# Performance work log

Hardware: AMD Instinct MI355X
Metric: run time of the kernel (lower is better)

## Reference

```python
"""Hybrid bidirectional encoder layer (parallel gated branches + product-key expert retrieval).

Inputs:
  x_prompt (BATCH, SEQ, D_MODEL), x_sample (DEC_BATCH, DEC_SEQ, D_MODEL), plus per-layer weights
  with a leading DEPTH axis (shared by both request groups).
Outputs:
  (y_prompt (BATCH, SEQ, D_MODEL), y_sample (DEC_BATCH, DEC_SEQ, D_MODEL)).

Per layer:
  h = RMSNorm(x); one combined projection h @ w_in -> [q | k | v | glu_a | glu_b | gates]
  branch A: Conformer conv module (GLU -> centred depthwise conv(31) -> LayerNorm -> swish -> pointwise to D_MODEL)
  branch B: dilated sliding-window attention, 3 head groups with (window, dilation) = (128,1),(512,4),(2048,16),
            partial rotary on the first quarter of each head dim; groups combined per head slot by softmax-denominator weights,
            then projected to D_MODEL
  merged = sigmoid(gate_B) * attn + sigmoid(gate_A) * conv; x = x + merged @ w_out
  x = x + PEER(RMSNorm(x))
Final RMSNorm.
"""
import jax, jax.numpy as jnp
from jax import lax
import numpy as np

D_MODEL = 1024
BATCH = 8
SEQ = 8192
DEPTH = 1
DEC_BATCH = 16
DEC_SEQ = 4096

HEAD_DIM = 64
N_GROUPS = 3
HEADS_PER_GROUP = 4
ATTN_WIDTH = N_GROUPS * HEADS_PER_GROUP * HEAD_DIM
ATTN_OUT_WIDTH = HEADS_PER_GROUP * HEAD_DIM
WINDOWS = (128, 512, 2048)
DILATIONS = (1, 4, 16)
ROT_DIM = HEAD_DIM // 4
ROPE_THETA = 500000.0
Q_BLOCK = 128
NEG_INF = -1e30
CONV_WIDTH = 512
CONV_KERNEL = 31
N_BRANCHES = 2
IN_COLS = 3 * ATTN_WIDTH + 2 * CONV_WIDTH + N_BRANCHES * D_MODEL
PEER_HEADS = 8
N_SUBKEYS = 128
N_EXPERTS = N_SUBKEYS * N_SUBKEYS
PEER_KEY_DIM = 256
PEER_TOPK = 16
TOKEN_BLOCK = 128
EPS = 1e-6


def rms_norm(x, g):
    xf = x.astype(jnp.float32)
    y = xf * lax.rsqrt(jnp.mean(xf * xf, axis=-1, keepdims=True) + EPS)
    return (y * g.astype(jnp.float32)).astype(x.dtype)


def partial_rotary(x, pos):
    half = ROT_DIM // 2
    inv = ROPE_THETA ** (-jnp.arange(half, dtype=jnp.float32) * 2.0 / ROT_DIM)
    ang = pos.astype(jnp.float32)[:, None] * inv[None, :]
    cos = jnp.cos(ang)[None, :, None, None, :]
    sin = jnp.sin(ang)[None, :, None, None, :]
    xf = x.astype(jnp.float32)
    x1 = xf[..., :half]
    x2 = xf[..., half:ROT_DIM]
    out = jnp.concatenate([x1 * cos - x2 * sin, x1 * sin + x2 * cos, xf[..., ROT_DIM:]], axis=-1)
    return out.astype(x.dtype)


def dilation_offsets():
    return np.stack([d * np.arange(-(w // (2 * d)), w // (2 * d) + 1)
                     for w, d in zip(WINDOWS, DILATIONS)]).astype(np.int32)


def dilated_attention(q, k, v):
    B, S = q.shape[0], q.shape[1]
    offs = jnp.asarray(dilation_offsets())
    scale = HEAD_DIM ** -0.5
    gather = jax.vmap(lambda t, ix: jnp.take(t, ix, axis=1), in_axes=(2, 0), out_axes=2)

    def block(i):
        start = i * Q_BLOCK
        pos = start + jnp.arange(Q_BLOCK, dtype=jnp.int32)
        idx = pos[None, :, None] + offs[:, None, :]
        valid = (idx >= 0) & (idx < S)
        idxc = jnp.clip(idx, 0, S - 1)
        qb = lax.dynamic_slice_in_dim(q, start, Q_BLOCK, axis=1)
        kb = gather(k, idxc)
        vb = gather(v, idxc)
        s = jnp.einsum('bqghd,bqgjhd->bqghj', qb, kb).astype(jnp.float32) * scale
        mask = jnp.transpose(valid, (1, 0, 2))[None, :, :, None, :]
        s = jnp.where(mask, s, NEG_INF)
        m = jnp.max(s, axis=-1, keepdims=True)
        p = jnp.exp(s - m)
        den = jnp.sum(p, axis=-1)
        o = jnp.einsum('bqghj,bqgjhd->bqghd', p.astype(vb.dtype), vb).astype(jnp.float32) / den[..., None]
        lse = m[..., 0] + jnp.log(den)
        w = jax.nn.softmax(lse, axis=2)
        out = jnp.sum(w[..., None] * o, axis=2)
        return out.astype(q.dtype)

    out = lax.map(block, jnp.arange(S // Q_BLOCK))
    return jnp.transpose(out, (1, 0, 2, 3, 4)).reshape(B, S, ATTN_OUT_WIDTH)


def conv_module(a, b, dw_w, dw_b, ln_g, ln_b, pw_w, pw_b):
    u = a * jax.nn.sigmoid(b)
    u = lax.conv_general_dilated(
        u, dw_w[:, None, :].astype(u.dtype), window_strides=(1,),
        padding=[(CONV_KERNEL // 2, CONV_KERNEL // 2)],
        dimension_numbers=('NWC', 'WIO', 'NWC'),
        feature_group_count=CONV_WIDTH) + dw_b
    uf = u.astype(jnp.float32)
    mu = jnp.mean(uf, axis=-1, keepdims=True)
    var = jnp.mean(jnp.square(uf - mu), axis=-1, keepdims=True)
    un = ((uf - mu) * lax.rsqrt(var + EPS) * ln_g.astype(jnp.float32) + ln_b.astype(jnp.float32)).astype(u.dtype)
    return jax.nn.silu(un) @ pw_w + pw_b


def peer(x, wq, keys, u, v):
    shape = x.shape
    t = x.reshape(-1, D_MODEL)
    n_blocks = t.shape[0] // TOKEN_BLOCK

    def block(xb):
        q = (xb @ wq).reshape(TOKEN_BLOCK, PEER_HEADS, 2, PEER_KEY_DIM // 2)
        s = jnp.einsum('thcd,hckd->thck', q, keys).astype(jnp.float32)
        s_top, i_top = lax.top_k(s, PEER_TOPK)
        cand = (s_top[:, :, 0, :, None] + s_top[:, :, 1, None, :]).reshape(TOKEN_BLOCK, PEER_HEADS, PEER_TOPK * PEER_TOPK)
        cand_id = (i_top[:, :, 0, :, None] * N_SUBKEYS + i_top[:, :, 1, None, :]).reshape(TOKEN_BLOCK, PEER_HEADS, PEER_TOPK * PEER_TOPK)
        best, sel = lax.top_k(cand, PEER_TOPK)
        ids = jnp.take_along_axis(cand_id, sel, axis=-1)
        g = jax.nn.softmax(best, axis=-1)
        u_sel = u[ids]
        v_sel = v[ids]
        act = jax.nn.gelu(jnp.einsum('td,thkd->thk', xb, u_sel).astype(jnp.float32), approximate=False)
        return jnp.einsum('thk,thkd->td', (g * act).astype(xb.dtype), v_sel)

    out = lax.map(block, t.reshape(n_blocks, TOKEN_BLOCK, D_MODEL))
    return out.reshape(shape)


def encoder_layer(x, norm1_g, w_in, b_gate, w_attn_up, conv_dw_w, conv_dw_b, conv_ln_g, conv_ln_b,
                  conv_pw_w, conv_pw_b, w_out, norm2_g, peer_wq, peer_keys, peer_u, peer_v):
    B, S, _ = x.shape
    h = rms_norm(x, norm1_g)
    proj = h @ w_in
    cuts = np.cumsum([ATTN_WIDTH, ATTN_WIDTH, ATTN_WIDTH, CONV_WIDTH, CONV_WIDTH]).tolist()
    q, k, vv, glu_a, glu_b, gates = jnp.split(proj, cuts, axis=-1)
    hs = (B, S, N_GROUPS, HEADS_PER_GROUP, HEAD_DIM)
    pos = jnp.arange(S, dtype=jnp.int32)
    q = partial_rotary(q.reshape(hs), pos)
    k = partial_rotary(k.reshape(hs), pos)
    attn = dilated_attention(q, k, vv.reshape(hs)) @ w_attn_up
    conv = conv_module(glu_a, glu_b, conv_dw_w, conv_dw_b, conv_ln_g, conv_ln_b, conv_pw_w, conv_pw_b)
    g = jax.nn.sigmoid((gates + b_gate).astype(jnp.float32)).astype(x.dtype).reshape(B, S, N_BRANCHES, D_MODEL)
    mixed = g[:, :, 0, :] * attn + g[:, :, 1, :] * conv
    x = x + mixed @ w_out
    x = x + peer(rms_norm(x, norm2_g), peer_wq, peer_keys, peer_u, peer_v)
    return x


def setup_inputs(seed: int = 0) -> dict:
    key = jax.random.key(seed)
    ks = jax.random.split(key, 20)
    f32 = jnp.float32
    nrm = lambda k, shape, s: jax.random.normal(k, shape, f32) * s
    L = DEPTH
    return {
        "x_prompt": nrm(ks[0], (BATCH, SEQ, D_MODEL), 1.0),
        "x_sample": nrm(ks[1], (DEC_BATCH, DEC_SEQ, D_MODEL), 1.0),
        "norm1_g": 1.0 + nrm(ks[2], (L, D_MODEL), 0.02),
        "w_in": nrm(ks[3], (L, D_MODEL, IN_COLS), D_MODEL ** -0.5),
        "b_gate": nrm(ks[4], (L, N_BRANCHES * D_MODEL), 0.02),
        "w_attn_up": nrm(ks[5], (L, ATTN_OUT_WIDTH, D_MODEL), ATTN_OUT_WIDTH ** -0.5),
        "conv_dw_w": nrm(ks[6], (L, CONV_KERNEL, CONV_WIDTH), CONV_KERNEL ** -0.5),
        "conv_dw_b": nrm(ks[7], (L, CONV_WIDTH), 0.02),
        "conv_ln_g": 1.0 + nrm(ks[8], (L, CONV_WIDTH), 0.02),
        "conv_ln_b": nrm(ks[9], (L, CONV_WIDTH), 0.02),
        "conv_pw_w": nrm(ks[10], (L, CONV_WIDTH, D_MODEL), CONV_WIDTH ** -0.5),
        "conv_pw_b": nrm(ks[11], (L, D_MODEL), 0.02),
        "w_out": nrm(ks[12], (L, D_MODEL, D_MODEL), D_MODEL ** -0.5),
        "norm2_g": 1.0 + nrm(ks[13], (L, D_MODEL), 0.02),
        "peer_wq": nrm(ks[14], (L, D_MODEL, PEER_HEADS * PEER_KEY_DIM), D_MODEL ** -0.5),
        "peer_keys": nrm(ks[15], (L, PEER_HEADS, 2, N_SUBKEYS, PEER_KEY_DIM // 2), (PEER_KEY_DIM // 2) ** -0.5),
        "peer_u": nrm(ks[16], (L, N_EXPERTS, D_MODEL), D_MODEL ** -0.5),
        "peer_v": nrm(ks[17], (L, N_EXPERTS, D_MODEL), (PEER_HEADS * PEER_TOPK) ** -0.5),
        "final_g": 1.0 + nrm(ks[18], (D_MODEL,), 0.02),
    }


def reference(x_prompt, x_sample, norm1_g, w_in, b_gate, w_attn_up, conv_dw_w, conv_dw_b, conv_ln_g,
              conv_ln_b, conv_pw_w, conv_pw_b, w_out, norm2_g, peer_wq, peer_keys, peer_u, peer_v, final_g):
    hp = x_prompt
    hsmp = x_sample
    for l in range(DEPTH):
        args = (norm1_g[l], w_in[l], b_gate[l], w_attn_up[l], conv_dw_w[l], conv_dw_b[l], conv_ln_g[l],
                conv_ln_b[l], conv_pw_w[l], conv_pw_b[l], w_out[l], norm2_g[l], peer_wq[l], peer_keys[l],
                peer_u[l], peer_v[l])
        hp = encoder_layer(hp, *args)
        hsmp = encoder_layer(hsmp, *args)
    y_prompt = rms_norm(hp, final_g)
    y_sample = rms_norm(hsmp, final_g)
    return (y_prompt, y_sample)
```

## Files before the change

### kernel.hip

```cpp
#include <hip/hip_runtime.h>
#include <hip/hip_cooperative_groups.h>
#include <cstdio>
#include <cmath>
#include <cstring>
namespace cg = cooperative_groups;

#define DI __device__ __forceinline__
typedef unsigned short bf16_t;
typedef short bf16x8 __attribute__((ext_vector_type(8)));
typedef short s16x4 __attribute__((ext_vector_type(4)));
typedef float f32x16 __attribute__((ext_vector_type(16)));
typedef __bf16 bf16v2 __attribute__((ext_vector_type(2)));
typedef float f32v2 __attribute__((ext_vector_type(2)));
typedef unsigned u32x4 __attribute__((ext_vector_type(4)));
typedef unsigned u32x2 __attribute__((ext_vector_type(2)));
#define SB_() __builtin_amdgcn_sched_barrier(0)
#define MFMA(a, b, c) __builtin_amdgcn_mfma_f32_32x32x16_bf16((a), (b), (c), 0, 0, 0)

constexpr int T_TOK = 131072;
constexpr int DM = 1024;
constexpr int NPANEL = T_TOK / 128;
constexpr int IN_COLS = 5376;
constexpr int N_EXP = 16384;

// ... 91 lines not shown
    acc[0][1] = MFMA(a0, b1, acc[0][1]);
    acc[1][0] = MFMA(a1, b0, acc[1][0]);
    acc[1][1] = MFMA(a1, b1, acc[1][1]);
  }
  __builtin_amdgcn_s_setprio(0);
}
DI void gemm_tile(const bf16_t* __restrict__ A, int lda, const bf16_t* __restrict__ B, int ldb, int K,
                  f32x16 (&acc)[2][2], char* smem) {
  const int tid = threadIdx.x, lane = tid & 63, w = tid >> 6, wm = w >> 1, wn = w & 1;
  bf16_t* sA = (bf16_t*)smem;
  bf16_t* sB = sA + 2 * 128 * LDT;
  const int r0 = tid >> 3, c0 = tid & 7;
  const bf16_t* ga = A + (size_t)r0 * lda + c0 * 8;
  const bf16_t* gb = B + (size_t)r0 * ldb + c0 * 8;
  const int aoff = (wm * 64 + (lane & 31)) * LDT + (lane >> 5) * 8;
  const int boff = (wn * 64 + (lane & 31)) * LDT + (lane >> 5) * 8;
  u32x4 ra0[4], rb0[4], ra1[4], rb1[4];
  gemm_ldg(ga, gb, lda, ldb, 0, ra0, rb0);
  gemm_ldg(ga, gb, lda, ldb, 64, ra1, rb1);
  __syncthreads();
  gemm_sts(sA, sB, r0, c0, ra0, rb0);
  __syncthreads();
  const int nk = K >> 6;
#pragma unroll 1
  for (int kt = 0; kt < nk; kt += 2) {
    if (kt + 2 < nk) gemm_ldg(ga, gb, lda, ldb, (kt + 2) * 64, ra0, rb0);
    gemm_mma(sA + aoff, sB + boff, acc);
    gemm_sts(sA + 128 * LDT, sB + 128 * LDT, r0, c0, ra1, rb1);
    __syncthreads();
    if (kt + 3 < nk) gemm_ldg(ga, gb, lda, ldb, (kt + 3) * 64, ra1, rb1);
    gemm_mma(sA + 128 * LDT + aoff, sB + 128 * LDT + boff, acc);
    if (kt + 2 < nk) gemm_sts(sA, sB, r0, c0, ra0, rb0);
    __syncthreads();
  }
}
DI void gemm_tile_s(const bf16_t* __restrict__ A, int lda, const bf16_t* __restrict__ B, int ldb, int K,
                    f32x16 (&acc)[2][2], char* smem) {
  const int tid = threadIdx.x, lane = tid & 63, w = tid >> 6, wm = w >> 1, wn = w & 1;
  bf16_t* sA = (bf16_t*)smem;
  bf16_t* sB = sA + 2 * 128 * LDT;
  const int r0 = tid >> 3, c0 = tid & 7;
  const bf16_t* ga = A + (size_t)r0 * lda + c0 * 8;
  const bf16_t* gb = B + (size_t)r0 * ldb + c0 * 8;
  const int aoff = (wm * 64 + (lane & 31)) * LDT + (lane >> 5) * 8;
  const int boff = (wn * 64 + (lane & 31)) * LDT + (lane >> 5) * 8;
  u32x4 ra[4], rb[4];
  gemm_ldg(ga, gb, lda, ldb, 0, ra, rb);
  __syncthreads();
  gemm_sts(sA, sB, r0, c0, ra, rb);
  __syncthreads();
  const int nk = K >> 6;
#pragma unroll 1
  for (int kt = 0; kt < nk; ++kt) {
    const int cur = kt & 1;
    if (kt + 1 < nk) gemm_ldg(ga, gb, lda, ldb, (kt + 1) * 64, ra, rb);
    gemm_mma(sA + cur * 128 * LDT + aoff, sB + cur * 128 * LDT + boff, acc);
    if (kt + 1 < nk) gemm_sts(sA + (cur ^ 1) * 128 * LDT, sB + (cur ^ 1) * 128 * LDT, r0, c0, ra, rb);
    __syncthreads();
  }
}
DI void zero_acc(f32x16 (&acc)[2][2]) {
#pragma unroll
  for (int a = 0; a < 2; ++a)
#pragma unroll
    for (int b = 0; b < 2; ++b)
#pragma unroll
      for (int i = 0; i < 16; ++i) acc[a][b][i] = 0.f;
}
DI void acc_to_lds(const f32x16 (&acc)[2][2], float* sC) {
  const int tid = threadIdx.x, lane = tid & 63, w = tid >> 6, wm = w >> 1, wn = w & 1, h = lane >> 5;
#pragma unroll
  for (int mi = 0; mi < 2; ++mi)
#pragma unroll
    for (int ni = 0; ni < 2; ++ni)
#pragma unroll
      for (int i = 0; i < 16; ++i)
        sC[(wm * 64 + mi * 32 + crow(i, h)) * LDC + wn * 64 + ni * 32 + (lane & 31)] = acc[mi][ni][i];
  __syncthreads();
}
DI void ld8(const float* s, float (&v)[8]) {
  float4 a = *(const float4*)s, b = *(const float4*)(s + 4);
  v[0] = a.x; v[1] = a.y; v[2] = a.z; v[3] = a.w; v[4] = b.x; v[5] = b.y; v[6] = b.z; v[7] = b.w;
}
DI u32x4 pack8(const float (&v)[8]) {
  u32x4 o;
  o.x = pack_bf16(v[0], v[1]); o.y = pack_bf16(v[2], v[3]); o.z = pack_bf16(v[4], v[5]); o.w = pack_bf16(v[6], v[7]);
  return o;
}

DI void transpose_tile(const float* __restrict__ src, int N, bf16_t* __restrict__ dst, int K, int k0, int n0,
                       bool is_win, float* sT) {
  const int tid = threadIdx.x;
  __syncthreads();
#pragma unroll 4
  for (int i = 0; i < 16; ++i) {
    int k = i * 4 + (tid >> 6), nn = tid & 63;
    int np = n0 + nn;
    int col = is_win ? win_colmap(np) : np;
    sT[k * 65 + nn] = src[(size_t)(k0 + k) * N + col];
  }
  __syncthreads();
#pragma unroll 4
  for (int i = 0; i < 16; ++i) {
    int nn = i * 4 + (tid >> 6), k = tid & 63;
    float v = sT[k * 65 + nn];
    dst[(size_t)(n0 + nn) * K + k0 + k] = (bf16_t)(pack_bf16(v, 0.f) & 0xffff);
  }
}
DI void convert_flat(const float* __restrict__ src, bf16_t* __restrict__ dst, size_t n4) {
  for (size_t i = (size_t)blockIdx.x * 256 + threadIdx.x; i < n4; i += (size_t)gridDim.x * 256) {
    float4 v = ((const float4*)src)[i];
    u32x2 o; o.x = pack_bf16(v.x, v.y); o.y = pack_bf16(v.z, v.w);
    ((u32x2*)dst)[i] = o;
  }
}
constexpr float U_SCALE = 64.0f, V_SCALE = 32.0f;
DI unsigned pk4_fp8(float a, float b, float c, float d) {
  int r = 0;
  r = __builtin_amdgcn_cvt_pk_fp8_f32(a, b, r, false);
  r = __builtin_amdgcn_cvt_pk_fp8_f32(c, d, r, true);
  return (unsigned)r;
}
DI void convert_fp8(const float* __restrict__ src, u32x4* __restrict__ dst, size_t n16, float sc) {
  for (size_t i = (size_t)blockIdx.x * 256 + threadIdx.x; i < n16; i += (size_t)gridDim.x * 256) {
    const float4* s4 = (const float4*)src + i * 4;
    float4 a = s4[0], b = s4[1], c = s4[2], d = s4[3];
    u32x4 o;
    o.x = pk4_fp8(a.x * sc, a.y * sc, a.z * sc, a.w * sc);
    o.y = pk4_fp8(b.x * sc, b.y * sc, b.z * sc, b.w * sc);
    o.z = pk4_fp8(c.x * sc, c.y * sc, c.z * sc, c.w * sc);
    o.w = pk4_fp8(d.x * sc, d.y * sc, d.z * sc, d.w * sc);
    const size_t e = i >> 6; const int c16 = (int)(i & 63);
    dst[(size_t)(c16 >> 4) * (N_EXP * 16) + e * 16 + (c16 & 15)] = o;
  }
}
DI void phase_prep(const Params& p, char* smem) {
  const int tid = threadIdx.x;
  float* sT = (float*)smem;
  for (int tile = blockIdx.x; tile < 2304; tile += gridDim.x) {
    int tl = tile;
    if (tl < 1344) { transpose_tile(p.w_in, IN_COLS, (bf16_t*)(p.ws + OFF_WIN), 1024, (tl / 84) * 64, (tl % 84) * 64, true, sT); continue; }
    tl -= 1344;
    if (tl < 512) { transpose_tile(p.peer_wq, 2048, (bf16_t*)(p.ws + OFF_WQ), 1024, (tl / 32) * 64, (tl % 32) * 64, false, sT); continue; }
    tl -= 512;
    if (tl < 256) { transpose_tile(p.w_out, 1024, (bf16_t*)(p.ws + OFF_WOUT), 1024, (tl / 16) * 64, (tl % 16) * 64, false, sT); continue; }
    tl -= 256;
    if (tl < 128) { transpose_tile(p.conv_pw_w, 1024, (bf16_t*)(p.ws + OFF_PW), 512, (tl / 16) * 64, (tl % 16) * 64, false, sT); continue; }
    tl -= 128;
    transpose_tile(p.w_attn_up, 1024, (bf16_t*)(p.ws + OFF_WUP), 256, (tl / 16) * 64, (tl % 16) * 64, false, sT);
  }
  convert_flat(p.peer_keys, (bf16_t*)(p.ws + OFF_KEYS), (size_t)16 * 128 * 128 / 4);
  convert_fp8(p.peer_u, (u32x4*)(p.ws + OFF_UB), (size_t)N_EXP * 1024 / 16, U_SCALE);
  convert_fp8(p.peer_v, (u32x4*)(p.ws + OFF_VB), (size_t)N_EXP * 1024 / 16, V_SCALE);
  float* rot = (float*)(p.ws + OFF_ROT);
  for (int i = blockIdx.x * 256 + tid; i < 8192 * 8; i += gridDim.x * 256) {
    int pos = i >> 3, j = i & 7;
    float fr = j == 0 ? p.if0 : j == 1 ? p.if1 : j == 2 ? p.if2 : j == 3 ? p.if3 : j == 4 ? p.if4 : j == 5 ? p.if5 : j == 6 ? p.if6 : p.if7;
    float ang = (float)pos * fr;
    double a = (double)ang;
    double kq = rint(a * 0.15915494309189535);
    float r = (float)(a - kq * 6.283185307179586);
    rot[pos * 16 + j] = cosf(r);
    rot[pos * 16 + 8 + j] = sinf(r);
  }
  bf16_t* H = (bf16_t*)(p.ws + OFF_H);
  const int lane = tid & 63;
  for (int t = blockIdx.x * 4 + (tid >> 6); t < T_TOK; t += gridDim.x * 4) {
    const float* xr = xrow_ptr(p, t);
    float4 v[4];
    float ss = 0.f;
#pragma unroll
    for (int i = 0; i < 4; ++i) {
      v[i] = *(const float4*)(xr + i * 256 + lane * 4);
      ss += v[i].x * v[i].x + v[i].y * v[i].y + v[i].z * v[i].z + v[i].w * v[i].w;
    }
    ss = wave_sum(ss);
    float rstd = rsqrtf(ss * (1.0f / 1024.0f) + 1e-6f);
#pragma unroll
    for (int i = 0; i < 4; ++i) {
      float4 g = *(const float4*)(p.norm1_g + i * 256 + lane * 4);
      u32x2 o;
      o.x = pack_bf16(v[i].x * rstd * g.x, v[i].y * rstd * g.y);
      o.y = pack_bf16(v[i].z * rstd * g.z, v[i].w * rstd * g.w);
      *(u32x2*)(H + (size_t)t * 1024 + i * 256 + lane * 4) = o;
    }
  }
}

DI void phase_inproj(const Params& p, char* smem) {
  const int tid = threadIdx.x;
  const bf16_t* H = (const bf16_t*)(p.ws + OFF_H);
  const bf16_t* Win = (const bf16_t*)(p.ws + OFF_WIN);
  const float* rot = (const float*)(p.ws + OFF_ROT);
  bf16_t* Q = (bf16_t*)((char*)p.out + OOFF_Q);
  bf16_t* Kb = (bf16_t*)((char*)p.out + OOFF_K);
  bf16_t* U = (bf16_t*)((char*)p.out + OOFF_U);
  bf16_t* V = (bf16_t*)(p.ws + OFF_V);
  float* sC = (float*)smem;
  const int xcd = blockIdx.x & 7, slot = blockIdx.x >> 3, nslots = gridDim.x >> 3;
  for (int g = slot; g < 128 * 26; g += nslots) {
    const int pc = g / (8 * 26), rr_ = g - pc * 8 * 26;
    const int nt = rr_ >> 3, panel = xcd * 128 + pc * 8 + (rr_ & 7);
    const bf16_t* Ap = H + (size_t)panel * 128 * 1024;
    {
      f32x16 acc[2][2];
      zero_acc(acc);
      gemm_tile(Ap, 1024, Win + (size_t)nt * 128 * 1024, 1024, 1024, acc, smem);
      float* srot = (float*)(smem + 128 * LDC * 4);
      if (nt < 12) {
        const int t0p = panel * 128;
        const int pos0 = t0p < 65536 ? (t0p & 8191) : (t0p & 4095);
        const float4* rs4 = (const float4*)(rot + pos0 * 16) + tid * 2;
        float4 r0 = rs4[0], r1 = rs4[1];
        ((float4*)srot)[tid * 2] = r0; ((float4*)srot)[tid * 2 + 1] = r1;
      }
      acc_to_lds(acc, sC);
      const int c8 = tid & 15;
#pragma unroll 2
      for (int i = 0; i < 8; ++i) {
        const int row = i * 16 + (tid >> 4);
        const int t = panel * 128 + row;
        float v[8];
        ld8(sC + row * LDC + c8 * 8, v);
        if (nt < 12) {
          const int hc = c8 & 7;
          float pv[8];
#pragma unroll
          for (int j = 0; j < 8; ++j) pv[j] = __shfl_xor(v[j], 1);
          if (hc < 2) {
            const float* cs = srot + row * 16;
#pragma unroll
            for (int j = 0; j < 8; ++j) {
              float c = cs[j], s = cs[8 + j];
              v[j] = (hc == 0) ? (v[j] * c - pv[j] * s) : (pv[j] * s + v[j] * c);
            }
          }
          if (nt < 6) {
#pragma unroll
            for (int j = 0; j < 8; ++j) v[j] *= 0.125f;
            *(u32x4*)(Q + (size_t)t * 768 + nt * 128 + c8 * 8) = pack8(v);
          } else {
            *(u32x4*)(Kb + (size_t)t * 768 + (nt - 6) * 128 + c8 * 8) = pack8(v);
          }
        } else if (nt < 18) {
          *(u32x4*)(V + (size_t)t * 768 + (nt - 12) * 128 + c8 * 8) = pack8(v);
        } else {
          if (c8 < 8) {
            float b[8];
            ld8(sC + row * LDC + 64 + c8 * 8, b);
#pragma unroll
            for (int j = 0; j < 8; ++j) v[j] = v[j] * sigmoidf_(b[j]);
            *(u32x4*)(U + (size_t)t * 512 + (nt - 18) * 64 + c8 * 8) = pack8(v);
          }
        }
      }
    }
  }
}

DI void attn_item(const Params& p, int idx, char* smem) {
  const int tid = threadIdx.x, lane = tid & 63, w = tid >> 6, h = lane >> 5, l31 = lane & 31;
  const int tb = idx / 12, head = idx % 12, g = head >> 2;
  const int log2d = g * 2;
  const int t0 = tb * 128;
  const int S = t0 < 65536 ? 8192 : 4096;
  const int seq0 = t0 & ~(S - 1);
  const int li = (t0 - seq0) >> 7;
  const int r = li & ((1 << log2d) - 1), b = li >> log2d;
  const int Sc = S >> log2d;
  const bf16_t* Q = (const bf16_t*)((const char*)p.out + OOFF_Q);
  const bf16_t* Kb = (const bf16_t*)((const char*)p.out + OOFF_K);
  const bf16_t* V = (const bf16_t*)(p.ws + OFF_V);
  bf16_t* AOP = (bf16_t*)(p.ws + OFF_AOP);
  float* LSE = (float*)(p.ws + OFF_LSE);
  bf16_t* sK = (bf16_t*)smem;
  bf16_t* sV = sK + 256 * 72;
  unsigned* sV32 = (unsigned*)sV;
  const int kc0 = b * 128 - 64;
  __syncthreads();
#pragma unroll
  for (int i = 0; i < 8; ++i) {
    int chunk = tid + 256 * i;
    int key = chunk >> 3, c = chunk & 7;
    int kc = kc0 + key;
    u32x4 val = u32x4{0u, 0u, 0u, 0u};
    if (kc >= 0 && kc < Sc) val = *(const u32x4*)(Kb + (size_t)(seq0 + r + (kc << log2d)) * 768 + head * 64 + c * 8);
    *(u32x4*)(sK + key * 72 + c * 8) = val;
  }
#pragma unroll
  for (int it = 0; it < 4; ++it) {
    int pairLow = tid & 15, dc = (tid >> 4) & 7, pairHigh = (tid >> 7) + 2 * it;
    int pair = pairHigh * 16 + pairLow;
    int kcA = kc0 + 2 * pair, kcB = kcA + 1;
    u32x4 va = u32x4{0u, 0u, 0u, 0u}, vb = u32x4{0u, 0u, 0u, 0u};
    if (kcA >= 0 && kcA < Sc) va = *(const u32x4*)(V + (size_t)(seq0 + r + (kcA << log2d)) * 768 + head * 64 + dc * 8);
    if (kcB >= 0 && kcB < Sc) vb = *(const u32x4*)(V + (size_t)(seq0 + r + (kcB << log2d)) * 768 + head * 64 + dc * 8);
    unsigned wa[4] = {va.x, va.y, va.z, va.w}, wb[4] = {vb.x, vb.y, vb.z, vb.w};
#pragma unroll
    for (int j = 0; j < 4; ++j) {
      sV32[(dc * 8 + 2 * j) * 132 + pair] = (wa[j] & 0xffffu) | (wb[j] << 16);
      sV32[(dc * 8 + 2 * j + 1) * 132 + pair] = (wa[j] >> 16) | (wb[j] & 0xffff0000u);
    }
  }
  const int qi = b * 128 + 32 * w + l31;
  const int tq = seq0 + r + (qi << log2d);
  bf16x8 qf[4];
// ... 206 lines not shown
#pragma unroll
  for (int it = 0; it < 16; ++it) {
    const unsigned m = dpp_max16(v[0]);
    if (li == it) res = m;
    const bool own = (v[0] == m);
    v[0] = own ? v[1] : v[0]; v[1] = own ? v[2] : v[1]; v[2] = own ? v[3] : v[2]; v[3] = own ? 0u : v[3];
  }
  return res;
}
DI unsigned slot_ab(int s) {
  int a, b;
  if (s < 16) { a = 0; b = s; }
  else if (s < 24) { a = 1; b = s - 16; }
  else if (s < 29) { a = 2; b = s - 24; }
  else if (s < 33) { a = 3; b = s - 29; }
  else if (s < 36) { a = 4; b = s - 33; }
  else if (s < 38) { a = 5; b = s - 36; }
  else if (s < 40) { a = 6; b = s - 38; }
  else if (s < 42) { a = 7; b = s - 40; }
  else if (s < 50) { a = s - 34; b = 0; }
  else { a = 0; b = 0; }
  return (unsigned)(a | (b << 4));
}

#define PANEL_PTRS \
  bf16_t* H = (bf16_t*)(p.ws + OFF_H); \
  const bf16_t* Win = (const bf16_t*)(p.ws + OFF_WIN); \
  const bf16_t* Wup = (const bf16_t*)(p.ws + OFF_WUP); \
  const bf16_t* Pw = (const bf16_t*)(p.ws + OFF_PW); \
  const bf16_t* Wout = (const bf16_t*)(p.ws + OFF_WOUT); \
  const bf16_t* Wq = (const bf16_t*)(p.ws + OFF_WQ); \
  const bf16_t* Keys = (const bf16_t*)(p.ws + OFF_KEYS); \
  const bf16_t* CA = (const bf16_t*)(p.ws + OFF_CA); \
  bf16_t* AOP = (bf16_t*)(p.ws + OFF_AOP); \
  const float* LSE = (const float*)(p.ws + OFF_LSE); \
  bf16_t* MIX = (bf16_t*)(p.ws + OFF_V); \
  bf16_t* QP = (bf16_t*)(p.ws + OFF_QP + (size_t)blockIdx.x * 65536); \
  unsigned* topb = (unsigned*)(p.ws + OFF_QP + (size_t)blockIdx.x * 65536 + 32768); \
  float* sC = (float*)smem; \
  (void)H; (void)Win; (void)Wup; (void)Pw; (void)Wout; (void)Wq; (void)Keys; (void)CA; (void)AOP; (void)LSE; (void)MIX; (void)QP; (void)topb; (void)sC;

DI void phase_combine(const Params& p) {
  bf16_t* AOP = (bf16_t*)(p.ws + OFF_AOP);
  const float* LSE = (const float*)(p.ws + OFF_LSE);
  for (int q = blockIdx.x * 256 + threadIdx.x; q < T_TOK * 32; q += gridDim.x * 256) {
    int t = q >> 5, c = q & 31, hh = c >> 3;
    float l0 = LSE[(size_t)t * 12 + hh], l1 = LSE[(size_t)t * 12 + 4 + hh], l2 = LSE[(size_t)t * 12 + 8 + hh];
    float m = fmaxf(l0, fmaxf(l1, l2));
    float e0 = __expf(l0 - m), e1 = __expf(l1 - m), e2 = __expf(l2 - m);
    float is = 1.0f / (e0 + e1 + e2);
    e0 *= is; e1 *= is; e2 *= is;
    bf16_t* base = AOP + (size_t)t * 768 + c * 8;
    u32x4 p0 = *(const u32x4*)base, p1 = *(const u32x4*)(base + 256), p2 = *(const u32x4*)(base + 512);
    unsigned a0[4] = {p0.x, p0.y, p0.z, p0.w}, a1[4] = {p1.x, p1.y, p1.z, p1.w}, a2[4] = {p2.x, p2.y, p2.z, p2.w};
    u32x4 o;
    unsigned ov[4];
#pragma unroll
    for (int j = 0; j < 4; ++j) {
      float lo = e0 * bf_lo(a0[j]) + e1 * bf_lo(a1[j]) + e2 * bf_lo(a2[j]);
      float hi = e0 * bf_hi(a0[j]) + e1 * bf_hi(a1[j]) + e2 * bf_hi(a2[j]);
      ov[j] = pack_bf16(lo, hi);
    }
    o.x = ov[0]; o.y = ov[1]; o.z = ov[2]; o.w = ov[3];
    *(u32x4*)base = o;
  }
}

DI void phase_mixed(const Params& p, char* smem) {
  const int tid = threadIdx.x;
  PANEL_PTRS
  const int xcd = blockIdx.x & 7, slot = blockIdx.x >> 3, nslots = gridDim.x >> 3;
  for (int g = slot; g < 128 * 8; g += nslots) {
    const int pc = g >> 6, rr_ = g & 63;
    const int nt = rr_ >> 3, panel = xcd * 128 + pc * 8 + (rr_ & 7);
    const int tbase = panel * 128;
    const bf16_t* Hp = H + (size_t)tbase * 1024;
#pragma unroll 1
    for (int pass = 0; pass < 2; ++pass) {
      const int c8 = tid & 15;
      {
        f32x16 acc[2][2];
        zero_acc(acc);
        gemm_tile(Hp, 1024, Win + (size_t)(3328 + pass * 1024 + nt * 128) * 1024, 1024, 1024, acc, smem);
        acc_to_lds(acc, sC);
        const float* bgp = p.b_gate + pass * 1024 + nt * 128 + c8 * 8;
        float4 b0 = *(const float4*)bgp, b1 = *(const float4*)(bgp + 4);
#pragma unroll 4
        for (int i = 0; i < 8; ++i) {
          int row = i * 16 + (tid >> 4);
          float v[8];
          ld8(sC + row * LDC + c8 * 8, v);
          v[0] = sigmoidf_(v[0] + b0.x); v[1] = sigmoidf_(v[1] + b0.y); v[2] = sigmoidf_(v[2] + b0.z); v[3] = sigmoidf_(v[3] + b0.w);
          v[4] = sigmoidf_(v[4] + b1.x); v[5] = sigmoidf_(v[5] + b1.y); v[6] = sigmoidf_(v[6] + b1.z); v[7] = sigmoidf_(v[7] + b1.w);
          *(u32x4*)(QP + row * 128 + c8 * 8) = pack8(v);
        }
      }
      {
        f32x16 acc[2][2];
        zero_acc(acc);
        {
          const bf16_t* A2 = pass ? CA + (size_t)tbase * 512 : AOP + (size_t)tbase * 768;
          const int lda2 = pass ? 512 : 768, K2 = pass ? 512 : 256;
          const bf16_t* B2 = pass ? Pw + (size_t)(nt * 128) * 512 : Wup + (size_t)(nt * 128) * 256;
          gemm_tile_s(A2, lda2, B2, K2, K2, acc, smem);
        }
        bf16_t* dstt = MIX + (size_t)tbase * 1024 + nt * 128;
        u32x4 gqa[8], oa[8];
#pragma unroll
        for (int i = 0; i < 8; ++i) {
          int row = i * 16 + (tid >> 4);
          gqa[i] = *(const u32x4*)(QP + row * 128 + c8 * 8);
          oa[i] = u32x4{0u, 0u, 0u, 0u};
          if (pass) oa[i] = *(const u32x4*)(dstt + (size_t)row * 1024 + c8 * 8);
        }
        SB_();
        acc_to_lds(acc, sC);
        float4 b0 = make_float4(0.f, 0.f, 0.f, 0.f), b1 = b0;
        if (pass) { const float* pbp = p.conv_pw_b + nt * 128 + c8 * 8; b0 = *(const float4*)pbp; b1 = *(const float4*)(pbp + 4); }
#pragma unroll
        for (int i = 0; i < 8; ++i) {
          int row = i * 16 + (tid >> 4);
          float v[8];
          ld8(sC + row * LDC + c8 * 8, v);
          const u32x4 gq = gqa[i];
          v[0] = (v[0] + b0.x) * bf_lo(gq.x); v[1] = (v[1] + b0.y) * bf_hi(gq.x);
          v[2] = (v[2] + b0.z) * bf_lo(gq.y); v[3] = (v[3] + b0.w) * bf_hi(gq.y);
          v[4] = (v[4] + b1.x) * bf_lo(gq.z); v[5] = (v[5] + b1.y) * bf_hi(gq.z);
          v[6] = (v[6] + b1.z) * bf_lo(gq.w); v[7] = (v[7] + b1.w) * bf_hi(gq.w);
          u32x4* dp = (u32x4*)(dstt + (size_t)row * 1024 + c8 * 8);
          {
            const u32x4 o = oa[i];
            v[0] += bf_lo(o.x); v[1] += bf_hi(o.x); v[2] += bf_lo(o.y); v[3] += bf_hi(o.y);
            v[4] += bf_lo(o.z); v[5] += bf_hi(o.z); v[6] += bf_lo(o.w); v[7] += bf_hi(o.w);
          }
          *dp = pack8(v);
        }
      }
    }
  }
}

DI void phase_x1(const Params& p, char* smem) {
  const int tid = threadIdx.x;
  PANEL_PTRS
  const int xcd = blockIdx.x & 7, slot = blockIdx.x >> 3, nslots = gridDim.x >> 3;
  for (int g = slot; g < 128 * 8; g += nslots) {
    const int pc = g >> 6, rr_ = g & 63;
    const int nt = rr_ >> 3, panel = xcd * 128 + pc * 8 + (rr_ & 7);
    const int tbase = panel * 128;
    f32x16 acc[2][2];
    zero_acc(acc);
    gemm_tile(MIX + (size_t)tbase * 1024, 1024, Wout + (size_t)(nt * 128) * 1024, 1024, 1024, acc, smem);
    const int c8 = tid & 15;
    float4 xa[8], xb[8];
#pragma unroll
    for (int i = 0; i < 8; ++i) {
      const float* xr = xrow_ptr(p, tbase + i * 16 + (tid >> 4)) + nt * 128 + c8 * 8;
      xa[i] = *(const float4*)xr; xb[i] = *(const float4*)(xr + 4);
    }
    SB_();
    acc_to_lds(acc, sC);
#pragma unroll
    for (int i = 0; i < 8; ++i) {
      int row = i * 16 + (tid >> 4);
      int t = tbase + row;
      float v[8];
      ld8(sC + row * LDC + c8 * 8, v);
      float* od = p.out + (size_t)t * 1024 + nt * 128 + c8 * 8;
      *(float4*)od = make_float4(v[0] + xa[i].x, v[1] + xa[i].y, v[2] + xa[i].z, v[3] + xa[i].w);
      *(float4*)(od + 4) = make_float4(v[4] + xb[i].x, v[5] + xb[i].y, v[6] + xb[i].z, v[7] + xb[i].w);
    }
  }
}

DI void phase_xn2(const Params& p) {
  bf16_t* H = (bf16_t*)(p.ws + OFF_H);
  const int lane = threadIdx.x & 63;
  for (int t = blockIdx.x * 4 + (threadIdx.x >> 6); t < T_TOK; t += gridDim.x * 4) {
    const float* xr = p.out + (size_t)t * 1024;
    float4 v[4];
    float ss = 0.f;
#pragma unroll
    for (int i = 0; i < 4; ++i) {
      v[i] = *(const float4*)(xr + i * 256 + lane * 4);
      ss += v[i].x * v[i].x + v[i].y * v[i].y + v[i].z * v[i].z + v[i].w * v[i].w;
    }
    ss = wave_sum(ss);
    float rstd = rsqrtf(ss * (1.0f / 1024.0f) + 1e-6f);
#pragma unroll
    for (int i = 0; i < 4; ++i) {
      float4 g = *(const float4*)(p.norm2_g + i * 256 + lane * 4);
      u32x2 o;
      o.x = pack_bf16(v[i].x * rstd * g.x, v[i].y * rstd * g.y);
      o.y = pack_bf16(v[i].z * rstd * g.z, v[i].w * rstd * g.w);
      *(u32x2*)(H + (size_t)t * 1024 + i * 256 + lane * 4) = o;
    }
  }
}

DI void phase_peerq(const Params& p, char* smem) {
  const int tid = threadIdx.x, lane = tid & 63, w = tid >> 6;
  PANEL_PTRS
  const int li16 = lane & 15, rg = lane >> 4, gbase = lane & 48;
  const unsigned pabp = slot_ab(li16 * 4) | (slot_ab(li16 * 4 + 1) << 8) | (slot_ab(li16 * 4 + 2) << 16) | (slot_ab(li16 * 4 + 3) << 24);
  const int xcd = blockIdx.x & 7, slot = blockIdx.x >> 3, nslots = gridDim.x >> 3;
  for (int g = slot; g < 128 * 8; g += nslots) {
    const int pc = g >> 6, rr_ = g & 63;
    const int hd = rr_ >> 3, panel = xcd * 128 + pc * 8 + (rr_ & 7);
    const int tbase = panel * 128;
    const bf16_t* Hp = H + (size_t)tbase * 1024;
#pragma unroll 1
    for (int c = 0; c < 2; ++c) {
      {
        f32x16 acc[2][2];
        zero_acc(acc);
        gemm_tile(Hp, 1024, Wq + (size_t)((hd * 2 + c) * 128) * 1024, 1024, 1024, acc, smem);
        acc_to_lds(acc, sC);
        store_tile_bf16(sC, QP, 128);
        __syncthreads();
      }
      {
        f32x16 acc[2][2];
        zero_acc(acc);
        gemm_tile_s(QP, 128, Keys + (size_t)(hd * 2 + c) * 128 * 128, 128, 128, acc, smem);
        acc_to_lds(acc, sC);
      }
#ifndef TOPK_REP
#define TOPK_REP 1
#endif
#pragma unroll 1
        for (int G_ = 0; G_ < 8 * TOPK_REP; ++G_) {
          const int row = w * 32 + (G_ & 7) * 4 + rg;
          unsigned k0mine = 0;
          if (c == 1) k0mine = topb[row * 16 + li16];
          unsigned v8[8];
          {
            float f[8];
            ld8(sC + row * LDC + li16 * 8, f);
#pragma unroll
            for (int q = 0; q < 8; ++q) v8[q] = (ord_key(f[q]) & ~127u) | (unsigned)(li16 * 8 + q);
          }
          const unsigned res = top16_from8(v8, li16);
          if (c == 0) {
            topb[row * 16 + li16] = res;
          } else {
            unsigned ck[4];
#pragma unroll
            for (int q = 0; q < 4; ++q) {
              const int a = (pabp >> (8 * q)) & 15, b = (pabp >> (8 * q + 4)) & 15;
              const unsigned ka = __shfl(k0mine, gbase | a), kb_ = __shfl(res, gbase | b);
              const float sum = ord_dec(ka & ~127u) + ord_dec(kb_ & ~127u);
              const int slot = li16 * 4 + q;
              ck[q] = slot < 50 ? ((ord_key(sum) & ~63u) | (unsigned)slot) : 0u;
            }
            const unsigned best = top16_from4(ck, li16);
            const int slot_b = (int)(best & 63u);
            const unsigned pk = __shfl(pabp, gbase | (slot_b >> 2));
            const unsigned ab = (pk >> (8 * (slot_b & 3))) & 255u;
            const unsigned i0 = __shfl(k0mine, gbase | (int)(ab & 15u)) & 127u;
            const unsigned i1 = __shfl(res, gbase | (int)(ab >> 4)) & 127u;
            const int id = (int)(i0 * 128u + i1);
            const float val = ord_dec(best & ~63u);
            const float top = __shfl(val, gbase);
            const float e = __expf(val - top);
            float es = e;
            es += __shfl_xor(es, 1); es += __shfl_xor(es, 2); es += __shfl_xor(es, 4); es += __shfl_xor(es, 8);
            char* rowp = (char*)(AOP + (size_t)(tbase + row) * 768);
            ((int*)(rowp + 512))[hd * 16 + li16] = id;
            ((float*)(rowp + 1024))[hd * 16 + li16] = e / es;
          }
        }
    }
  }
}

DI float gelu_exact(float x) { return 0.5f * x * (1.0f + erff(x * 0.70710678118654752f)); }
DI float dot2bf(unsigned a, unsigned b, float c) {
  return __builtin_amdgcn_fdot2_f32_bf16(__builtin_bit_cast(bf16v2, a), __builtin_bit_cast(bf16v2, b), c, false);
}
#define FMA2(a, b, c) __builtin_elementwise_fma((a), (b), (c))
#define CVT8(w, hi) __builtin_amdgcn_cvt_pk_f32_fp8((int)(w), (hi))
DI void peer_load_u(const unsigned char* UB, const int* idl, int ch, int sub, int li, u32x4 (&buf)[4][4]) {
#pragma unroll
  for (int g = 0; g < 4; ++g) {
    const int e = idl[(ch * 4 + g) * 4 + sub];
    const u32x4* urow = (const u32x4*)(UB + (size_t)e * 1024);
#pragma unroll
    for (int i = 0; i < 4; ++i) buf[g][i] = urow[i * 16 + li];
  }
}
DI void peer_comp_u(const u32x4 (&buf)[4][4], const f32v2 (&xf)[4][8], const float* gwl, float* cbuf, int ch, int sub, int li) {
  float mine = 0.f;
#pragma unroll
  for (int g = 0; g < 4; ++g) {
    f32v2 acc2 = {0.f, 0.f};
#pragma unroll
    for (int i = 0; i < 4; ++i) {
      acc2 = FMA2(CVT8(buf[g][i].x, false), xf[i][0], acc2);
      acc2 = FMA2(CVT8(buf[g][i].x, true), xf[i][1], acc2);
      acc2 = FMA2(CVT8(buf[g][i].y, false), xf[i][2], acc2);
      acc2 = FMA2(CVT8(buf[g][i].y, true), xf[i][3], acc2);
      acc2 = FMA2(CVT8(buf[g][i].z, false), xf[i][4], acc2);
      acc2 = FMA2(CVT8(buf[g][i].z, true), xf[i][5], acc2);
      acc2 = FMA2(CVT8(buf[g][i].w, false), xf[i][6], acc2);
      acc2 = FMA2(CVT8(buf[g][i].w, true), xf[i][7], acc2);
    }
    float acc = acc2.x + acc2.y;
    acc += __shfl_xor(acc, 1); acc += __shfl_xor(acc, 2); acc += __shfl_xor(acc, 4); acc += __shfl_xor(acc, 8);
    mine = (li == g) ? acc : mine;
  }
  if (li < 4) {
    const int j = (ch * 4 + li) * 4 + sub;
    cbuf[j] = gelu_exact(mine) * gwl[j] * (1.0f / V_SCALE);
  }
}
DI void peer_load_v(const unsigned char* VB, const int* idl, int ch, int lane, u32x4 (&buf)[16]) {
#pragma unroll
  for (int r = 0; r < 16; ++r) {
    const int e = idl[ch * 16 + r];
    buf[r] = ((const u32x4*)(VB + (size_t)e * 1024))[lane];
  }
}
DI void peer_comp_v(const u32x4 (&buf)[16], const float* cbuf, int ch, f32v2 (&o2)[8]) {
#pragma unroll
  for (int r = 0; r < 16; ++r) {
    const float c = cbuf[ch * 16 + r];
    const f32v2 c2 = {c, c};
    o2[0] = FMA2(c2, CVT8(buf[r].x, false), o2[0]);
    o2[1] = FMA2(c2, CVT8(buf[r].x, true), o2[1]);
    o2[2] = FMA2(c2, CVT8(buf[r].y, false), o2[2]);
    o2[3] = FMA2(c2, CVT8(buf[r].y, true), o2[3]);
    o2[4] = FMA2(c2, CVT8(buf[r].z, false), o2[4]);
    o2[5] = FMA2(c2, CVT8(buf[r].z, true), o2[5]);
    o2[6] = FMA2(c2, CVT8(buf[r].w, false), o2[6]);
    o2[7] = FMA2(c2, CVT8(buf[r].w, true), o2[7]);
  }
}
DI void wave_lds_sync() {
  __builtin_amdgcn_fence(__ATOMIC_RELEASE, "wavefront");
  __builtin_amdgcn_wave_barrier();
  __builtin_amdgcn_fence(__ATOMIC_ACQUIRE, "wavefront");
}
DI float dpp_sum16(float x) {
  x += __builtin_bit_cast(float, __builtin_amdgcn_update_dpp(0, __builtin_bit_cast(int, x), 0xB1, 0xF, 0xF, false));
  x += __builtin_bit_cast(float, __builtin_amdgcn_update_dpp(0, __builtin_bit_cast(int, x), 0x4E, 0xF, 0xF, false));
  x += __builtin_bit_cast(float, __builtin_amdgcn_update_dpp(0, __builtin_bit_cast(int, x), 0x141, 0xF, 0xF, false));
  x += __builtin_bit_cast(float, __builtin_amdgcn_update_dpp(0, __builtin_bit_cast(int, x), 0x140, 0xF, 0xF, false));
  return x;
}
#define PEER_DOT8(B, ACC) { \
    f32v2 a2_ = {0.f, 0.f}; \
    a2_ = FMA2(CVT8((B).x, false), xf[0], a2_); a2_ = FMA2(CVT8((B).x, true), xf[1], a2_); \
    a2_ = FMA2(CVT8((B).y, false), xf[2], a2_); a2_ = FMA2(CVT8((B).y, true), xf[3], a2_); \
    a2_ = FMA2(CVT8((B).z, false), xf[4], a2_); a2_ = FMA2(CVT8((B).z, true), xf[5], a2_); \
    a2_ = FMA2(CVT8((B).w, false), xf[6], a2_); a2_ = FMA2(CVT8((B).w, true), xf[7], a2_); \
    ACC = dpp_sum16(a2_.x + a2_.y); }
#define PEER_AXPY8(B, C) { \
    const f32v2 c2_ = {(C), (C)}; \
    o2[0] = FMA2(c2_, CVT8((B).x, false), o2[0]); o2[1] = FMA2(c2_, CVT8((B).x, true), o2[1]); \
    o2[2] = FMA2(c2_, CVT8((B).y, false), o2[2]); o2[3] = FMA2(c2_, CVT8((B).y, true), o2[3]); \
    o2[4] = FMA2(c2_, CVT8((B).z, false), o2[4]); o2[5] = FMA2(c2_, CVT8((B).z, true), o2[5]); \
    o2[6] = FMA2(c2_, CVT8((B).w, false), o2[6]); o2[7] = FMA2(c2_, CVT8((B).w, true), o2[7]); }
#define PEER_LD4(BUF, TAB, IDV, Q) { _Pragma("unroll") for (int g_ = 0; g_ < 4; ++g_) \
    BUF[g_] = *(const u32x4*)((TAB) + (size_t)(IDV)[((Q) * 4 + g_) * 4 + sub] * 256 + li * 16); }

DI void phase_peer_u(const Params& p, char* smem) {
  const int tid = threadIdx.x, lane = tid & 63, w = tid >> 6, sub = lane >> 4, li = lane & 15;
  const bf16_t* XN = (const bf16_t*)(p.ws + OFF_H);
  const char* AOPc = p.ws + OFF_AOP;
  int* idl = (int*)smem + w * 512;
  const int tstride = gridDim.x * 4, tfirst = __builtin_amdgcn_readfirstlane(blockIdx.x * 4 + w);
#pragma unroll 1
  for (int k = 0; k < 4; ++k) {
    const unsigned char* UBk = (const unsigned char*)(p.ws + OFF_UB) + (size_t)k * (N_EXP * 256);
    u32x4 b0[4], b1[4], b2[4], b3[4];
    u32x4 xa, xb;
    wave_lds_sync();
    {
      const int* ids = (const int*)(AOPc + (size_t)tfirst * 1536 + 512);
      const int i0 = ids[lane], i1 = ids[64 + lane];
      idl[lane] = i0; idl[64 + lane] = i1;
      const u32x4* xrow = (const u32x4*)(XN + (size_t)tfirst * 1024 + k * 256 + li * 16);
      xa = xrow[0]; xb = xrow[1];
    }
    wave_lds_sync();
    PEER_LD4(b0, UBk, idl, 0); PEER_LD4(b1, UBk, idl, 1); PEER_LD4(b2, UBk, idl, 2);
    int cur = 0;
#pragma unroll 1
    for (int t0 = tfirst; t0 < T_TOK; t0 += tstride) {
      const int t = __builtin_amdgcn_readfirstlane(t0);
      const int tn = t + tstride;
      const bool has_next = tn < T_TOK;
      const int* idc = idl + cur * 128;
      int* idn = idl + (cur ^ 1) * 128;
      const float* gw = (const float*)(AOPc + (size_t)t * 1536 + 1024);
      float* CBt = (float*)(p.ws + OFF_CB) + (size_t)t * 128;
      f32v2 xf[8];
      {
        const float sc = 1.0f / U_SCALE;
        xf[0] = f32v2{bf_lo(xa.x) * sc, bf_hi(xa.x) * sc}; xf[1] = f32v2{bf_lo(xa.y) * sc, bf_hi(xa.y) * sc};
        xf[2] = f32v2{bf_lo(xa.z) * sc, bf_hi(xa.z) * sc}; xf[3] = f32v2{bf_lo(xa.w) * sc, bf_hi(xa.w) * sc};
        xf[4] = f32v2{bf_lo(xb.x) * sc, bf_hi(xb.x) * sc}; xf[5] = f32v2{bf_lo(xb.y) * sc, bf_hi(xb.y) * sc};
        xf[6] = f32v2{bf_lo(xb.z) * sc, bf_hi(xb.z) * sc}; xf[7] = f32v2{bf_lo(xb.w) * sc, bf_hi(xb.w) * sc};
      }
      int ni0 = 0, ni1 = 0;
      if (has_next) {
        const int* idsn = (const int*)(AOPc + (size_t)tn * 1536 + 512);
        ni0 = idsn[lane]; ni1 = idsn[64 + lane];
        const u32x4* xrow = (const u32x4*)(XN + (size_t)tn * 1024 + k * 256 + li * 16);
        xa = xrow[0]; xb = xrow[1];
      }
      const int j0 = li * 4 + sub, j1 = (16 + li) * 4 + sub;
      float pr0 = 0.f, pr1 = 0.f, gg0 = 0.f, gg1 = 0.f;
      if (k > 0) { pr0 = CBt[j0]; pr1 = CBt[j1]; }
      if (k == 3) { gg0 = gw[j0]; gg1 = gw[j1]; }
      float mine0 = 0.f, mine1 = 0.f, acc;
#define U_STEP(C, BC, BP, MINE, GB) \
      if ((C) + 3 < 8) { PEER_LD4(BP, UBk, idc, (C) + 3); } else if (has_next) { PEER_LD4(BP, UBk, idn, (C) + 3 - 8); } \
      SB_(); \
      _Pragma("unroll") for (int g = 0; g < 4; ++g) { PEER_DOT8(BC[g], acc); MINE = (li == (GB) + g) ? acc : MINE; } \
      SB_();
      U_STEP(0, b0, b3, mine0, 0)
      U_STEP(1, b1, b0, mine0, 4)
      U_STEP(2, b2, b1, mine0, 8)
      U_STEP(3, b3, b2, mine0, 12)
      if (has_next) { idn[lane] = ni0; idn[64 + lane] = ni1; }
      wave_lds_sync();
      U_STEP(4, b0, b3, mine1, 0)
      U_STEP(5, b1, b0, mine1, 4)
      U_STEP(6, b2, b1, mine1, 8)
      U_STEP(7, b3, b2, mine1, 12)
      float c0 = pr0 + mine0, c1 = pr1 + mine1;
      if (k == 3) { c0 = gelu_exact(c0) * gg0 * (1.0f / V_SCALE); c1 = gelu_exact(c1) * gg1 * (1.0f / V_SCALE); }
      CBt[j0] = c0; CBt[j1] = c1;
      cur ^= 1;
    }
  }
}

DI void phase_peer_v(const Params& p, char* smem) {
  const int tid = threadIdx.x, lane = tid & 63, w = tid >> 6, sub = lane >> 4, li = lane & 15;
  const char* AOPc = p.ws + OFF_AOP;
  int* idl = (int*)smem + w * 384;
  float* cbuf = (float*)(idl + 256);
  float* SS = (float*)(p.ws + OFF_SS);
#pragma unroll 1
  for (int k = 0; k < 4; ++k) {
    const unsigned char* VBk = (const unsigned char*)(p.ws + OFF_VB) + (size_t)k * (N_EXP * 256);
#pragma unroll 1
    for (int t0 = blockIdx.x * 4 + w; t0 < T_TOK; t0 += gridDim.x * 4) {
      const int t = __builtin_amdgcn_readfirstlane(t0);
      const int* ids = (const int*)(AOPc + (size_t)t * 1536 + 512);
      const float* CBt = (const float*)(p.ws + OFF_CB) + (size_t)t * 128;
      wave_lds_sync();
      {
        const int i0 = ids[lane], i1 = ids[64 + lane];
        const float c0 = CBt[lane], c1 = CBt[64 + lane];
        idl[lane] = i0; idl[64 + lane] = i1; cbuf[lane] = c0; cbuf[64 + lane] = c1;
      }
      float* zp = p.out + (size_t)t * 1024 + k * 256 + li * 16 + sub * 4;
      const float4 x4 = *(const float4*)zp;
      wave_lds_sync();
      u32x4 bA[16], bB[16];
#pragma unroll
      for (int g = 0; g < 16; ++g) bA[g] = *(const u32x4*)(VBk + (size_t)idl[g * 4 + sub] * 256 + li * 16);
#pragma unroll
      for (int g = 0; g < 16; ++g) bB[g] = *(const u32x4*)(VBk + (size_t)idl[(16 + g) * 4 + sub] * 256 + li * 16);
      SB_();
      f32v2 o2[8];
#pragma unroll
      for (int i = 0; i < 8; ++i) o2[i] = f32v2{0.f, 0.f};
#pragma unroll
      for (int g = 0; g < 16; ++g) {
        const float c = cbuf[g * 4 + sub];
        const f32v2 c2 = {c, c};
        o2[0] = FMA2(c2, CVT8(bA[g].x, false), o2[0]); o2[1] = FMA2(c2, CVT8(bA[g].x, true), o2[1]);
        o2[2] = FMA2(c2, CVT8(bA[g].y, false), o2[2]); o2[3] = FMA2(c2, CVT8(bA[g].y, true), o2[3]);
        o2[4] = FMA2(c2, CVT8(bA[g].z, false), o2[4]); o2[5] = FMA2(c2, CVT8(bA[g].z, true), o2[5]);
        o2[6] = FMA2(c2, CVT8(bA[g].w, false), o2[6]); o2[7] = FMA2(c2, CVT8(bA[g].w, true), o2[7]);
      }
#pragma unroll
      for (int g = 0; g < 16; ++g) {
        const float c = cbuf[(16 + g) * 4 + sub];
        const f32v2 c2 = {c, c};
        o2[0] = FMA2(c2, CVT8(bB[g].x, false), o2[0]); o2[1] = FMA2(c2, CVT8(bB[g].x, true), o2[1]);
        o2[2] = FMA2(c2, CVT8(bB[g].y, false), o2[2]); o2[3] = FMA2(c2, CVT8(bB[g].y, true), o2[3]);
        o2[4] = FMA2(c2, CVT8(bB[g].z, false), o2[4]); o2[5] = FMA2(c2, CVT8(bB[g].z, true), o2[5]);
        o2[6] = FMA2(c2, CVT8(bB[g].w, false), o2[6]); o2[7] = FMA2(c2, CVT8(bB[g].w, true), o2[7]);
      }
      float o[16];
#pragma unroll
      for (int i = 0; i < 8; ++i) {
        float a = o2[i].x, b = o2[i].y;
        a += __shfl_xor(a, 16); a += __shfl_xor(a, 32);
        b += __shfl_xor(b, 16); b += __shfl_xor(b, 32);
        o[2 * i] = a; o[2 * i + 1] = b;
      }
      float4 z;
      z.x = x4.x + (sub == 0 ? o[0] : sub == 1 ? o[4] : sub == 2 ? o[8] : o[12]);
      z.y = x4.y + (sub == 0 ? o[1] : sub == 1 ? o[5] : sub == 2 ? o[9] : o[13]);
      z.z = x4.z + (sub == 0 ? o[2] : sub == 1 ? o[6] : sub == 2 ? o[10] : o[14]);
      z.w = x4.w + (sub == 0 ? o[3] : sub == 1 ? o[7] : sub == 2 ? o[11] : o[15]);
      *(float4*)zp = z;
      float ss = wave_sum(z.x * z.x + z.y * z.y + z.z * z.z + z.w * z.w);
      if (lane == 0) SS[t] = (k == 0 ? 0.f : SS[t]) + ss;
    }
  }
  __syncthreads();
#pragma unroll 1
  for (int t0 = blockIdx.x * 4 + w; t0 < T_TOK; t0 += gridDim.x * 4) {
    const int t = __builtin_amdgcn_readfirstlane(t0);
    const float rstd = rsqrtf(SS[t] * (1.0f / 1024.0f) + 1e-6f);
    float* zo = p.out + (size_t)t * 1024;
#pragma unroll
    for (int q = 0; q < 4; ++q) {
      float4 z = *(const float4*)(zo + q * 256 + lane * 4);
      float4 g = *(const float4*)(p.final_g + q * 256 + lane * 4);
      *(float4*)(zo + q * 256 + lane * 4) = make_float4(z.x * rstd * g.x, z.y * rstd * g.y, z.z * rstd * g.z, z.w * rstd * g.w);
    }
  }
}

__global__ void __launch_bounds__(256, 2) mega_kernel(Params p) {
  __shared__ __attribute__((aligned(16))) char smem[SMEM_BYTES];
  cg::grid_group grid = cg::this_grid();
#ifndef PHASE_MASK
#define PHASE_MASK 31
#endif
  const int lo = p.phase_lo, hi = p.phase_hi;
#ifndef PROBE_DUP
#define PROBE_DUP 0
#endif
  if (PROBE_DUP & 1) {
    phase_prep(p, smem); grid.sync();
    phase_inproj(p, smem); grid.sync();
    phase_mixers(p, smem); grid.sync();
  }
  if (PROBE_DUP & 4) { phase_prep(p, smem); grid.sync(); phase_inproj(p, smem); grid.sync(); }
  if (PROBE_DUP & 8) { phase_prep(p, smem); grid.sync(); }
  if (lo <= 0 && 0 < hi) { if (PHASE_MASK & 1) phase_prep(p, smem); if (1 < hi) grid.sync(); }
  if (lo <= 1 && 1 < hi) { if (PHASE_MASK & 2) phase_inproj(p, smem); if (2 < hi) grid.sync(); }
  if (lo <= 2 && 2 < hi) { if (PHASE_MASK & 4) phase_mixers(p, smem); if (3 < hi) grid.sync(); }
  if (lo <= 3 && 3 < hi) {
    if (PHASE_MASK & 8) {
      phase_combine(p); grid.sync();
      phase_mixed(p, smem); grid.sync();
      phase_x1(p, smem); grid.sync();
      phase_xn2(p); grid.sync();
      phase_peerq(p, smem);
    }
    if (4 < hi) grid.sync();
  }
  if (lo <= 4 && 4 < hi) { if (PHASE_MASK & 16) {
#ifndef NO_PU
phase_peer_u(p, smem);
#endif
grid.sync();
#ifndef NO_PV
phase_peer_v(p, smem);
#endif
 } }
}

extern "C" void kernel_launch(void* const* d_in, const int* in_sizes, int n_in, void* d_out, int out_size,
                              void* d_ws, size_t ws_size, hipStream_t stream) {
  (void)in_sizes; (void)n_in; (void)out_size;
  if (ws_size < WS_NEED) {
    fprintf(stderr, "workspace too small: %zu < %zu\n", ws_size, (size_t)WS_NEED);
    return;
  }
  static int grid_blocks = 0;
  if (!grid_blocks) {
    int dev = 0, cus = 0, per_cu = 0;
    hipGetDevice(&dev);
    hipDeviceGetAttribute(&cus, hipDeviceAttributeMultiprocessorCount, dev);
    hipOccupancyMaxActiveBlocksPerMultiprocessor(&per_cu, mega_kernel, 256, 0);
    if (per_cu < 1) per_cu = 1;
    if (per_cu > 2) per_cu = 2;
    grid_blocks = cus * per_cu;
    if (grid_blocks > 512) grid_blocks = 512;
  }
  Params p;
  memset(&p, 0, sizeof(p));
  const float** pp = (const float**)&p;
  for (int i = 0; i < 19; ++i) pp[i] = (const float*)d_in[i];
  p.out = (float*)d_out;
  p.ws = (char*)d_ws;
  { float* f = &p.if0; for (int i = 0; i < 8; ++i) f[i] = (float)pow(500000.0, -(double)i * 2.0 / 16.0); }
  p.phase_lo = 0;
  p.phase_hi = 5;
  void* args[] = {&p};
  hipError_t e = hipLaunchCooperativeKernel((void*)mega_kernel, dim3(grid_blocks), dim3(256), args, 0, stream);
  if (e != hipSuccess) fprintf(stderr, "cooperative launch failed: %s (grid %d)\n", hipGetErrorString(e), grid_blocks);
}
```

Baseline: 8.895 ms.

## Fuse second RMSNorm into residual epilogue and defer rstd scaling

The separate xn2 pass and its grid barrier are removed. The x1 residual epilogue now writes gamma-scaled, unnormalised bf16 activations directly and accumulates each token's sum of squares into a workspace buffer with atomics. The per-token rstd is applied later, to the query projection in peerq and to the expert scores in peer_u, where it is linear. This avoids a full re-read of the fp32 output and a grid-wide sync, at the cost of atomics, an extra zeroing pass, and bf16 rounding of unnormalised values.

Result: no change. 8.817 ms (-0.9%).

```diff
diff --git a/kernel.hip b/kernel.hip
--- a/kernel.hip
+++ b/kernel.hip
@@ -267,6 +267,7 @@
   convert_flat(p.peer_keys, (bf16_t*)(p.ws + OFF_KEYS), (size_t)16 * 128 * 128 / 4);
   convert_fp8(p.peer_u, (u32x4*)(p.ws + OFF_UB), (size_t)N_EXP * 1024 / 16, U_SCALE);
   convert_fp8(p.peer_v, (u32x4*)(p.ws + OFF_VB), (size_t)N_EXP * 1024 / 16, V_SCALE);
+  for (int i = blockIdx.x * 256 + tid; i < T_TOK; i += gridDim.x * 256) ((float*)(p.ws + OFF_SS))[i] = 0.f;
   float* rot = (float*)(p.ws + OFF_ROT);
   for (int i = blockIdx.x * 256 + tid; i < 8192 * 8; i += gridDim.x * 256) {
     int pos = i >> 3, j = i & 7;
@@ -779,6 +780,8 @@
     zero_acc(acc);
     gemm_tile(MIX + (size_t)tbase * 1024, 1024, Wout + (size_t)(nt * 128) * 1024, 1024, 1024, acc, smem);
     const int c8 = tid & 15;
+    float* SSQ = (float*)(p.ws + OFF_SS);
+    const float4 g2a = *(const float4*)(p.norm2_g + nt * 128 + c8 * 8), g2b = *(const float4*)(p.norm2_g + nt * 128 + c8 * 8 + 4);
     float4 xa[8], xb[8];
 #pragma unroll
     for (int i = 0; i < 8; ++i) {
@@ -794,8 +797,17 @@
       float v[8];
       ld8(sC + row * LDC + c8 * 8, v);
       float* od = p.out + (size_t)t * 1024 + nt * 128 + c8 * 8;
-      *(float4*)od = make_float4(v[0] + xa[i].x, v[1] + xa[i].y, v[2] + xa[i].z, v[3] + xa[i].w);
-      *(float4*)(od + 4) = make_float4(v[4] + xb[i].x, v[5] + xb[i].y, v[6] + xb[i].z, v[7] + xb[i].w);
+      v[0] += xa[i].x; v[1] += xa[i].y; v[2] += xa[i].z; v[3] += xa[i].w;
+      v[4] += xb[i].x; v[5] += xb[i].y; v[6] += xb[i].z; v[7] += xb[i].w;
+      *(float4*)od = make_float4(v[0], v[1], v[2], v[3]);
+      *(float4*)(od + 4) = make_float4(v[4], v[5], v[6], v[7]);
+      float sq = 0.f;
+#pragma unroll
+      for (int j = 0; j < 8; ++j) sq += v[j] * v[j];
+      sq += __shfl_xor(sq, 1); sq += __shfl_xor(sq, 2); sq += __shfl_xor(sq, 4); sq += __shfl_xor(sq, 8);
+      if (c8 == 0) atomicAdd(SSQ + t, sq);
+      v[0] *= g2a.x; v[1] *= g2a.y; v[2] *= g2a.z; v[3] *= g2a.w; v[4] *= g2b.x; v[5] *= g2b.y; v[6] *= g2b.z; v[7] *= g2b.w;
+      *(u32x4*)(H + (size_t)t * 1024 + nt * 128 + c8 * 8) = pack8(v);
     }
   }
 }
@@ -843,7 +855,20 @@
         zero_acc(acc);
         gemm_tile(Hp, 1024, Wq + (size_t)((hd * 2 + c) * 128) * 1024, 1024, 1024, acc, smem);
         acc_to_lds(acc, sC);
-        store_tile_bf16(sC, QP, 128);
+        {
+          const float* SSQ = (const float*)(p.ws + OFF_SS);
+          const int c8 = tid & 15;
+#pragma unroll 2
+          for (int i = 0; i < 8; ++i) {
+            int row = i * 16 + (tid >> 4);
+            const float rs = rsqrtf(SSQ[tbase + row] * (1.0f / 1024.0f) + 1e-6f);
+            float v[8];
+            ld8(sC + row * LDC + c8 * 8, v);
+#pragma unroll
+            for (int j = 0; j < 8; ++j) v[j] *= rs;
+            *(u32x4*)(QP + row * 128 + c8 * 8) = pack8(v);
+          }
+        }
         __syncthreads();
       }
       {
@@ -1058,7 +1083,10 @@
       U_STEP(6, b2, b1, mine1, 8)
       U_STEP(7, b3, b2, mine1, 12)
       float c0 = pr0 + mine0, c1 = pr1 + mine1;
-      if (k == 3) { c0 = gelu_exact(c0) * gg0 * (1.0f / V_SCALE); c1 = gelu_exact(c1) * gg1 * (1.0f / V_SCALE); }
+      if (k == 3) {
+        const float rs = rsqrtf(((const float*)(p.ws + OFF_SS))[t] * (1.0f / 1024.0f) + 1e-6f);
+        c0 = gelu_exact(c0 * rs) * gg0 * (1.0f / V_SCALE); c1 = gelu_exact(c1 * rs) * gg1 * (1.0f / V_SCALE);
+      }
       CBt[j0] = c0; CBt[j1] = c1;
       cur ^= 1;
     }
@@ -1173,7 +1201,6 @@
       phase_combine(p); grid.sync();
       phase_mixed(p, smem); grid.sync();
       phase_x1(p, smem); grid.sync();
-      phase_xn2(p); grid.sync();
       phase_peerq(p, smem);
     }
     if (4 < hi) grid.sync();
```
